# Performance work log

Hardware: AMD Instinct MI355X
Metric: run time of the kernel (lower is better)

Reference implementation:

```python
"""Hybrid bidirectional encoder trunk of DEPTH layers with parallel head groups (Hymba-style).

Each layer: x <- x + W_out( concat[ RMSNorm_A(A(h)) * silu(g_A), RMSNorm_B(B(h)) * silu(g_B) ] ),
with h = RMSNorm(x) and all q/k/v/gate columns from ONE combined input projection of h.
  A: grouped-query attention, per-head RMS-normalised q/k, 2-D axial rotary positions
     (row = t // GRID_W, col = t % GRID_W), dense bidirectional, swept in 128-query blocks.
  B: LongNet-style dilated sliding-window attention, centred (window, dilation) patterns
     (128,1), (512,4), (2048,16), keys gathered by stride, ALiBi distance penalty, the three
     pattern outputs merged per position weighted by their softmax denominators.
Final RMSNorm.
Inputs: x (BATCH, SEQ, D_MODEL) float32 plus stacked per-layer weights.
Output: (BATCH, SEQ, D_MODEL).
"""
import jax, jax.numpy as jnp
from jax import lax
import numpy as np

D_MODEL = 2048
BATCH = 2
SEQ = 8192
DEPTH = 4

HEAD_DIM = 128
A_HEADS = 8
A_KV_HEADS = 2
A_GROUP = A_HEADS // A_KV_HEADS
B_HEADS = 8
D_A = A_HEADS * HEAD_DIM
D_B = B_HEADS * HEAD_DIM
KV_DIM = A_KV_HEADS * HEAD_DIM
D_MIX = D_A + D_B
D_IN = 2 * D_A + 2 * KV_DIM + 4 * D_B
GRID_W = 64
AXIS_DIM = HEAD_DIM // 2
ROPE_THETA = 10000.0
Q_BLOCK = 128
DILATED_PATTERNS = ((128, 1), (512, 4), (2048, 16))
MAX_REACH = 1024
ALIBI_SLOPES = (2.0 ** -np.arange(1, B_HEADS + 1)).astype(np.float32)
SCALE = HEAD_DIM ** -0.5
EPS = 1e-6
NEG_INF = -1e30


def rms_norm(x, w):
    xf = x.astype(jnp.float32)
    y = xf * lax.rsqrt(jnp.mean(xf * xf, axis=-1, keepdims=True) + EPS)
    return (y * w.astype(jnp.float32)).astype(x.dtype)


def axial_rope_tables(T):
    rows = T // GRID_W
    row = jnp.broadcast_to(jnp.arange(rows, dtype=jnp.float32)[:, None], (rows, GRID_W)).reshape(-1)
    col = jnp.broadcast_to(jnp.arange(GRID_W, dtype=jnp.float32)[None, :], (rows, GRID_W)).reshape(-1)
    inv_freq = ROPE_THETA ** (-jnp.arange(0, AXIS_DIM, 2, dtype=jnp.float32) / AXIS_DIM)
    ang_r = row[:, None] * inv_freq[None, :]
    ang_c = col[:, None] * inv_freq[None, :]
    return (jnp.cos(ang_r), jnp.sin(ang_r), jnp.cos(ang_c), jnp.sin(ang_c))


def rotate_axis(x, cos, sin):
    x1, x2 = jnp.split(x, 2, axis=-1)
    return jnp.concatenate([x1 * cos - x2 * sin, x1 * sin + x2 * cos], axis=-1)


def apply_axial_rope(x, tables):
    cr, sr, cc, sc = tables
    xf = x.astype(jnp.float32)
    out = jnp.concatenate([rotate_axis(xf[..., :AXIS_DIM], cr, sr),
                           rotate_axis(xf[..., AXIS_DIM:], cc, sc)], axis=-1)
    return out.astype(x.dtype)


def axial_gqa(q, k, v, q_gain, k_gain, tables):
    B_, T = q.shape[0], q.shape[1]
    nb = T // Q_BLOCK
    q = apply_axial_rope(rms_norm(q, q_gain).transpose(0, 2, 1, 3), tables)
    k = apply_axial_rope(rms_norm(k, k_gain).transpose(0, 2, 1, 3), tables)
    v = v.transpose(0, 2, 1, 3)
    qb = jnp.moveaxis(q.reshape(B_, A_KV_HEADS, A_GROUP, nb, Q_BLOCK, HEAD_DIM), 3, 0)

    def one_block(qblk):
        s = jnp.einsum('bkgqd,bksd->bkgqs', qblk, k, preferred_element_type=jnp.float32) * SCALE
        p = jax.nn.softmax(s, axis=-1).astype(v.dtype)
        return jnp.einsum('bkgqs,bksd->bkgqd', p, v)

    o = lax.map(one_block, qb)
    o = jnp.moveaxis(o, 0, 3).reshape(B_, A_HEADS, T, HEAD_DIM)
    return o.transpose(0, 2, 1, 3).reshape(B_, T, D_A)


def dilated_attention(q, k, v):
    B_, T = q.shape[0], q.shape[1]
    nb = T // Q_BLOCK
    q = q.transpose(0, 2, 1, 3)
    pad = ((0, 0), (0, 0), (MAX_REACH, MAX_REACH), (0, 0))
    kp = jnp.pad(k.transpose(0, 2, 1, 3), pad)
    vp = jnp.pad(v.transpose(0, 2, 1, 3), pad)
    span = Q_BLOCK + 2 * MAX_REACH
    qb = jnp.moveaxis(q.reshape(B_, B_HEADS, nb, Q_BLOCK, HEAD_DIM), 2, 0)

    patterns = []
    for w, d in DILATED_PATTERNS:
        n = w // (2 * d)
        offs = (np.arange(-n, n + 1) * d).astype(np.int32)
        idx = np.arange(Q_BLOCK, dtype=np.int32)[:, None] + MAX_REACH + offs[None, :]
        bias = -ALIBI_SLOPES[:, None, None] * np.abs(offs).astype(np.float32)[None, None, :]
        patterns.append((offs, idx, bias))

    def one_block(args):
        blk, qblk = args
        t0 = blk * Q_BLOCK
        kc = lax.dynamic_slice_in_dim(kp, t0, span, axis=2)
        vc = lax.dynamic_slice_in_dim(vp, t0, span, axis=2)
        outs, lses = [], []
        for offs, idx, bias in patterns:
            kg = kc[:, :, idx, :]
            vg = vc[:, :, idx, :]
            pos = t0 + jnp.arange(Q_BLOCK)[:, None] + offs[None, :]
            valid = (pos >= 0) & (pos < T)
            s = jnp.einsum('bhqd,bhqjd->bhqj', qblk, kg, preferred_element_type=jnp.float32) * SCALE + bias
            s = jnp.where(valid, s, NEG_INF)
            lse = jax.nn.logsumexp(s, axis=-1, keepdims=True)
            p = jnp.exp(s - lse).astype(vg.dtype)
            outs.append(jnp.einsum('bhqj,bhqjd->bhqd', p, vg, preferred_element_type=jnp.float32))
            lses.append(lse)
        wts = jax.nn.softmax(jnp.stack(lses, axis=0), axis=0)
        o = jnp.sum(wts * jnp.stack(outs, axis=0), axis=0)
        return o.astype(qblk.dtype)

    o = lax.map(one_block, (jnp.arange(nb), qb))
    o = jnp.moveaxis(o, 0, 2).reshape(B_, B_HEADS, T, HEAD_DIM)
    return o.transpose(0, 2, 1, 3).reshape(B_, T, D_B)


def setup_inputs(seed: int = 0) -> dict:
    key = jax.random.key(seed)
    ks = jax.random.split(key, 9)
    f32 = jnp.float32
    x = jax.random.normal(ks[0], (BATCH, SEQ, D_MODEL), f32)
    norm_w = 1.0 + 0.02 * jax.random.normal(ks[1], (DEPTH, D_MODEL), f32)
    w_in = jax.random.normal(ks[2], (DEPTH, D_MODEL, D_IN), f32) * D_MODEL ** -0.5
    q_norm_a = 1.0 + 0.02 * jax.random.normal(ks[3], (DEPTH, HEAD_DIM), f32)
    k_norm_a = 1.0 + 0.02 * jax.random.normal(ks[4], (DEPTH, HEAD_DIM), f32)
    out_norm_a = 1.0 + 0.02 * jax.random.normal(ks[5], (DEPTH, D_A), f32)
    out_norm_b = 1.0 + 0.02 * jax.random.normal(ks[6], (DEPTH, D_B), f32)
    w_out = jax.random.normal(ks[7], (DEPTH, D_MIX, D_MODEL), f32) * D_MIX ** -0.5
    final_norm = 1.0 + 0.02 * jax.random.normal(ks[8], (D_MODEL,), f32)
    return {'x': x, 'norm_w': norm_w, 'w_in': w_in, 'q_norm_a': q_norm_a, 'k_norm_a': k_norm_a,
            'out_norm_a': out_norm_a, 'out_norm_b': out_norm_b, 'w_out': w_out, 'final_norm': final_norm}


def reference(x, norm_w, w_in, q_norm_a, k_norm_a, out_norm_a, out_norm_b, w_out, final_norm):
    B_, T, _ = x.shape
    tables = axial_rope_tables(T)
    splits = [int(s) for s in np.cumsum([D_A, KV_DIM, KV_DIM, D_A, D_B, D_B, D_B])]
    for l in range(DEPTH):
        h = rms_norm(x, norm_w[l])
        proj = h @ w_in[l]
        q_a, k_a, v_a, g_a, q_b, k_b, v_b, g_b = jnp.split(proj, splits, axis=-1)
        y_a = axial_gqa(q_a.reshape(B_, T, A_HEADS, HEAD_DIM),
                        k_a.reshape(B_, T, A_KV_HEADS, HEAD_DIM),
                        v_a.reshape(B_, T, A_KV_HEADS, HEAD_DIM),
                        q_norm_a[l], k_norm_a[l], tables)
        y_b = dilated_attention(q_b.reshape(B_, T, B_HEADS, HEAD_DIM),
                                k_b.reshape(B_, T, B_HEADS, HEAD_DIM),
                                v_b.reshape(B_, T, B_HEADS, HEAD_DIM))
        y = jnp.concatenate([rms_norm(y_a, out_norm_a[l]) * jax.nn.silu(g_a),
                             rms_norm(y_b, out_norm_b[l]) * jax.nn.silu(g_b)], axis=-1)
        x = x + y @ w_out[l]
    return rms_norm(x, final_norm)
```

## Files before the change

kernel.hip:

```cpp
#include <hip/hip_runtime.h>
#include <hip/hip_bf16.h>
#include <hip/hip_cooperative_groups.h>
#include <cstdio>
#include <cstdint>
namespace cg = cooperative_groups;

#ifndef MK_DUP
#define MK_DUP 0
#endif
#define DUPREP(k) for (int rep_ = 0; rep_ < 1 + ((MK_DUP >> (k)) & 1); ++rep_)
#ifndef MK_ONE_LAUNCH
#define MK_ONE_LAUNCH 1
#endif

constexpr int BATCH = 2, T = 8192, DM = 2048, DEPTH = 4, HD = 128, DA = 1024, DB = 1024, DIN = 6656, M = BATCH * T;
constexpr int C_QA = 0, C_KA = 1024, C_VA = 1280, C_GA = 1536, C_QB = 2560, C_KB = 3584, C_VB = 4608, C_GB = 5632;
constexpr int H_QA = 0, H_KA = 8, H_VA = 10, H_GA = 12, H_QB = 20, H_KB = 28, H_VB = 36, H_GB = 44;
constexpr float EPS = 1e-6f;
__device__ __forceinline__ int otid() { int t = threadIdx.x; asm volatile("" : "+v"(t)); return t; }

namespace pg8 {
#define PG8_LAS __attribute__((address_space(3)))
typedef unsigned short bf16_t;
typedef short bf16x8 __attribute__((ext_vector_type(8)));
// ... 185 lines not shown
            PG8_LDA(At, 0, 1); PG8_STAGE(PG8_SA(0, 0), a2, voffA);
            PG8_BAR; PG8_WAIT_L(0); PG8_MMA(1, 0, At, B0); PG8_BAR; PG8_SCHED;
            PG8_STAGE(PG8_SB(0, 1), b2 + hstep, voffB);
            PG8_WAIT_V(6); PG8_BAR; PG8_MMA(1, 1, At, B1); PG8_BAR;
            PG8_LDB(B0, 1, 0); PG8_SCHED; PG8_LDA(At, 1, 0); PG8_STAGE(PG8_SA(0, 1), a2 + hstep, voffA);
            PG8_WAIT_L(8); PG8_BAR; PG8_WAIT_L(0); PG8_MMA(0, 0, At, B0); PG8_BAR; PG8_SCHED;
            PG8_LDB(B1, 1, 1); PG8_STAGE(PG8_SB(1, 0), b3, voffB);
            PG8_BAR; PG8_WAIT_L(0); PG8_MMA(0, 1, At, B1); PG8_BAR;
            PG8_LDA(At, 1, 1); PG8_STAGE(PG8_SA(1, 0), a3, voffA);
            PG8_BAR; PG8_WAIT_L(0); PG8_MMA(1, 0, At, B0); PG8_BAR; PG8_SCHED;
            PG8_STAGE(PG8_SB(1, 1), b3 + hstep, voffB);
            PG8_WAIT_V(6); PG8_BAR; PG8_MMA(1, 1, At, B1); PG8_BAR;
            }
        }
        if constexpr (ALIGN_EPI) { if (wr == 0) PG8_BAR; }
        if constexpr (!Epi::AFTER_DRAIN) { E(acc, cur, wr, wc, fr, fq); S.done(cur); }
        if (!has_next) break;
#pragma unroll
        for (int a = 0; a < 2; ++a)
#pragma unroll
            for (int b = 0; b < 2; ++b)
#pragma unroll
                for (int m = 0; m < 4; ++m)
#pragma unroll
                    for (int n = 0; n < 2; ++n) acc[a][b][m][n] = (f32x4){0.f, 0.f, 0.f, 0.f};
        cur = nxt; cA = nA; cB = nB; ++ui;
        if constexpr (ALIGN_EPI) { if (wr == 1) PG8_BAR; }
    }
    PG8_WAIT_V(0);
    if constexpr (!ALIGN_EPI) { if (wr == 0) PG8_BAR; }
    PG8_BAR;
    if constexpr (Epi::AFTER_DRAIN) { E.fused(acc, cur, wr, wc, fr, fq, lds, wid, lane); S.done(cur); }
#undef PG8_SA
#undef PG8_SB
#undef PG8_STAGE
#undef PG8_LDA
#undef PG8_LDB
#undef PG8_MMA
#undef PG8_WAIT_V
#undef PG8_WAIT_L
#undef PG8_BAR
#undef PG8_SCHED
}
}
#define PG8_SP2 true
#define PG8_ALIGN true
namespace att {
using bf16 = __hip_bfloat16;
constexpr int D = 128, NW = 8, QBLK = 32, KVBLK = 64;
constexpr float SCALE = 0.088388347648318440f;
constexpr float THR = 8.f;
constexpr size_t SHM_V = KVBLK * D * 2, SHM_K = KVBLK * D * 2, SHM_ATTN = 2 * SHM_V + 2 * SHM_K + NW * 64 * 4;
using bf16x8 = __attribute__((ext_vector_type(8))) short;
using s16x4  = __attribute__((ext_vector_type(4))) short;
using f32x16 = __attribute__((ext_vector_type(16))) float;
using f32x8  = __attribute__((ext_vector_type(8))) float;
using u32x4  = __attribute__((ext_vector_type(4))) unsigned;
#define KSWZ(row, colB) ((row) * 256 + ((colB) ^ (((row) & 7) << 4)))
#define SBAR() __builtin_amdgcn_sched_barrier(0)
__device__ __forceinline__ int crow(int r, int hi) { return (r & 3) + 8 * (r >> 2) + 4 * hi; }
__device__ __forceinline__ unsigned cvtpk(float lo, float hi) {
  unsigned r; asm volatile("v_cvt_pk_bf16_f32 %0, %1, %2" : "=v"(r) : "v"(lo), "v"(hi)); return r;
}
template <typename TIn> struct Stage;
template <> struct Stage<bf16>  { using T = bf16x8;
  __device__ static __forceinline__ T ld8(const bf16* p) { return *reinterpret_cast<const bf16x8*>(p); }
  __device__ static __forceinline__ bf16x8 tobf(T x) { return x; } };
template <> struct Stage<float> { using T = f32x8;
  __device__ static __forceinline__ T ld8(const float* p) { return *reinterpret_cast<const f32x8*>(p); }
  __device__ static __forceinline__ bf16x8 tobf(T x) {
    u32x4 w = {cvtpk(x[0], x[1]), cvtpk(x[2], x[3]), cvtpk(x[4], x[5]), cvtpk(x[6], x[7])}; return *reinterpret_cast<bf16x8*>(&w); } };

__device__ __forceinline__ void partialSM(f32x16& p0, f32x16& p1, float& m_reg, float& mn, float& alpha) {
  constexpr float C = SCALE * 1.4426950408889634f;
  float pmax = p0[0]; for (int r = 1; r < 16; ++r) pmax = fmaxf(pmax, p0[r]); for (int r = 0; r < 16; ++r) pmax = fmaxf(pmax, p1[r]);
  { auto rr = __builtin_amdgcn_permlane32_swap(__float_as_uint(pmax), __float_as_uint(pmax), false, false);
    pmax = fmaxf(__uint_as_float(rr[0]), __uint_as_float(rr[1])); }
  if (__builtin_expect(__all(pmax - m_reg <= THR / SCALE), 1)) { mn = m_reg; alpha = 1.f; }
  else { mn = fmaxf(m_reg, pmax); alpha = __builtin_amdgcn_exp2f((m_reg - mn) * C); m_reg = mn; }
  float mnC = -mn * C;
  for (int r = 0; r < 16; ++r) p0[r] = fmaf(p0[r], C, mnC); for (int r = 0; r < 16; ++r) p1[r] = fmaf(p1[r], C, mnC);
  for (int r = 0; r < 16; ++r) p0[r] = __builtin_amdgcn_exp2f(p0[r]);
}
__device__ __forceinline__ void finishSM(f32x16& p0, f32x16& p1, float alpha, float& l_reg, bf16x8& pa0, bf16x8& pa1, bf16x8& pa2, bf16x8& pa3) {
  for (int r = 0; r < 16; ++r) p1[r] = __builtin_amdgcn_exp2f(p1[r]);
  float ps = 0; for (int r = 0; r < 16; ++r) ps += p0[r]; for (int r = 0; r < 16; ++r) ps += p1[r];
  { auto rr = __builtin_amdgcn_permlane32_swap(__float_as_uint(ps), __float_as_uint(ps), false, false);
    ps = __uint_as_float(rr[0]) + __uint_as_float(rr[1]); }
  l_reg = l_reg * alpha + ps;
#define PK4(P, BASE, OUT) do { unsigned a0 = cvtpk(P[BASE + 0], P[BASE + 1]), a1 = cvtpk(P[BASE + 2], P[BASE + 3]);   \
    unsigned b0 = cvtpk(P[BASE + 4], P[BASE + 5]), b1 = cvtpk(P[BASE + 6], P[BASE + 7]);                              \
    auto r0 = __builtin_amdgcn_permlane32_swap(a0, b0, false, false); auto r1 = __builtin_amdgcn_permlane32_swap(a1, b1, false, false); \
    u32x4 w = {r0[0], r1[0], r0[1], r1[1]}; OUT = *reinterpret_cast<bf16x8*>(&w); } while (0)
  PK4(p0, 0, pa0); PK4(p0, 8, pa1); PK4(p1, 0, pa2); PK4(p1, 8, pa3);
#undef PK4
}
__device__ __forceinline__ void qkt(f32x16& p0, f32x16& p1, const bf16* Ks, const bf16x8* qr, int r32, int hi) {
  p0 = f32x16{}; p1 = f32x16{};
  for (int d0 = 0; d0 < 8; ++d0) { int cb = (d0 * 16 + hi * 8) * 2;
    bf16x8 b0 = *reinterpret_cast<const bf16x8*>((const char*)Ks + KSWZ(r32, cb));
    bf16x8 b1 = *reinterpret_cast<const bf16x8*>((const char*)Ks + KSWZ(32 + r32, cb));
    p0 = __builtin_amdgcn_mfma_f32_32x32x16_bf16(b0, qr[d0], p0, 0, 0, 0);
    p1 = __builtin_amdgcn_mfma_f32_32x32x16_bf16(b1, qr[d0], p1, 0, 0, 0); }
}
__device__ __forceinline__ int v_st(int k, int c) { const int kk = (k & ~0xC) | ((k & 4) << 1) | ((k & 8) >> 1); return ((kk >> 3) * 4 + (c >> 5)) * 512 + ((kk & 7) * 32 + (c & 31)) * 2; }
__device__ __forceinline__ int v_rd_base(int lane) { return ((lane & 3) << 3) | (((lane >> 2) & 3) << 6) | (((lane >> 4) & 1) << 5) | (((lane >> 5) & 1) << 8); }
constexpr int v_rd_off(int d0, int ks, int half) { return d0 * 512 + ks * 4096 + half * 2048; }
template <int OFF> __device__ __forceinline__ s16x4 tr_read(int vb) {
  s16x4 r; asm volatile("ds_read_b64_tr_b16 %0, %1 offset:%2" : "=&v"(r) : "v"(vb), "i"(OFF) : "memory"); return r;
}
template <int D0> __device__ __forceinline__ void pv_one(f32x16& od, int vb, bf16x8 pa0, bf16x8 pa1, bf16x8 pa2, bf16x8 pa3) {
  const s16x4 l0 = tr_read<v_rd_off(D0, 0, 0)>(vb), h0 = tr_read<v_rd_off(D0, 0, 1)>(vb), l1 = tr_read<v_rd_off(D0, 1, 0)>(vb), h1 = tr_read<v_rd_off(D0, 1, 1)>(vb);
  const s16x4 l2 = tr_read<v_rd_off(D0, 2, 0)>(vb), h2 = tr_read<v_rd_off(D0, 2, 1)>(vb), l3 = tr_read<v_rd_off(D0, 3, 0)>(vb), h3 = tr_read<v_rd_off(D0, 3, 1)>(vb);
  asm volatile("s_waitcnt lgkmcnt(0)" ::: "memory"); SBAR();
#define PK(L, H) (bf16x8){L[0], L[1], L[2], L[3], H[0], H[1], H[2], H[3]}
  od = __builtin_amdgcn_mfma_f32_32x32x16_bf16(pa0, PK(l0, h0), od, 0, 0, 0);
  od = __builtin_amdgcn_mfma_f32_32x32x16_bf16(pa1, PK(l1, h1), od, 0, 0, 0);
  od = __builtin_amdgcn_mfma_f32_32x32x16_bf16(pa2, PK(l2, h2), od, 0, 0, 0);
  od = __builtin_amdgcn_mfma_f32_32x32x16_bf16(pa3, PK(l3, h3), od, 0, 0, 0);
#undef PK
}
__device__ __forceinline__ void pv_d0(f32x16* o, int vb, bf16x8 pa0, bf16x8 pa1, bf16x8 pa2, bf16x8 pa3) {
  pv_one<0>(o[0], vb, pa0, pa1, pa2, pa3); pv_one<1>(o[1], vb, pa0, pa1, pa2, pa3); pv_one<2>(o[2], vb, pa0, pa1, pa2, pa3); pv_one<3>(o[3], vb, pa0, pa1, pa2, pa3);
}
constexpr int crow0(int r) { return (r & 3) + 8 * (r >> 2); }
constexpr float LOG2E = 1.4426950408889634f;
__device__ __forceinline__ void partialSM_dil(f32x16& p0, f32x16& p1, float& m_reg, float& mn, float& alpha, float dq, float dlo, float dhi, float nslopeC) {
  constexpr float C = SCALE * LOG2E;
#pragma unroll
  for (int r = 0; r < 16; ++r) {
    const float d0 = dq + (float)crow0(r), d1 = d0 + 32.f;
    const float t0 = fmaf(p0[r], C, nslopeC * fabsf(d0)), t1 = fmaf(p1[r], C, nslopeC * fabsf(d1));
    p0[r] = (d0 >= dlo && d0 <= dhi) ? t0 : -1e30f;
    p1[r] = (d1 >= dlo && d1 <= dhi) ? t1 : -1e30f;
  }
  float pmax = p0[0];
#pragma unroll
  for (int r = 1; r < 16; ++r) pmax = fmaxf(pmax, p0[r]);
#pragma unroll
  for (int r = 0; r < 16; ++r) pmax = fmaxf(pmax, p1[r]);
  { auto rr = __builtin_amdgcn_permlane32_swap(__float_as_uint(pmax), __float_as_uint(pmax), false, false);
    pmax = fmaxf(__uint_as_float(rr[0]), __uint_as_float(rr[1])); }
  if (__builtin_expect(__all(pmax - m_reg <= THR * LOG2E), 1)) { mn = m_reg; alpha = 1.f; }
  else { mn = fmaxf(m_reg, pmax); alpha = __builtin_amdgcn_exp2f(m_reg - mn); m_reg = mn; }
#pragma unroll
  for (int r = 0; r < 16; ++r) { p0[r] = p0[r] - mn; p1[r] = p1[r] - mn; }
#pragma unroll
  for (int r = 0; r < 16; ++r) p0[r] = __builtin_amdgcn_exp2f(p0[r]);
}

template <bool DIL>
__device__ __forceinline__ void attn_body(const bf16* __restrict__ Qb, const bf16* __restrict__ Kh, const bf16* __restrict__ Vh, long qs, long ks,
                                          bf16* __restrict__ Ob, long os, float* __restrict__ lse_o, int lse_s, int i0, int nsub, float nslopeC, int seq, char* lds) {
  using St = Stage<bf16>;
  const int tid = otid(), wid = __builtin_amdgcn_readfirstlane(tid >> 6), lane = tid & 63, r32 = lane & 31, hi = lane >> 5;
  bf16* V_lds = (bf16*)lds; bf16* K_lds = (bf16*)(lds + 2 * SHM_V);
  float* ws = (float*)(lds + 2 * SHM_V + 2 * SHM_K) + wid * 64; float* li_l = ws; float* al_l = ws + 32;
  float m_reg = -1e30f, l_reg = 0; f32x16 o[4] = {}; bf16x8 qr[8];
  const bf16* Qw = Qb + (long)(wid * QBLK + r32) * qs + hi * 8;
#pragma unroll
  for (int d0 = 0; d0 < 8; ++d0) qr[d0] = St::ld8(Qw + d0 * 16);
  const int sr = tid >> 4, sc = (tid & 15) * 8, vst0 = v_st(sr, sc), vst1 = v_st(32 + sr, sc);
  const int vb0 = (int)(uintptr_t)V_lds + v_rd_base(lane);
  constexpr int SDEPTH = 1;
  struct { typename St::T vs0, vs1, ks0, ks1; } sr_[SDEPTH];
  const int kb = DIL ? i0 - 64 : 0;
#define KROW(k) (DIL ? (long)min(max(kb + (k), 0), nsub - 1) : (long)(k))
#define SLOAD(i, k0) do { const long ra_ = KROW((k0) + sr) * ks + sc, rb_ = KROW((k0) + 32 + sr) * ks + sc; \
    sr_[i].vs0 = St::ld8(&Vh[ra_]); sr_[i].vs1 = St::ld8(&Vh[rb_]); sr_[i].ks0 = St::ld8(&Kh[ra_]); sr_[i].ks1 = St::ld8(&Kh[rb_]); } while (0)
#define SWRITE(b, i) do { *(bf16x8*)((char*)V_lds + (b) * SHM_V + vst0) = St::tobf(sr_[i].vs0);          \
    *(bf16x8*)((char*)V_lds + (b) * SHM_V + vst1) = St::tobf(sr_[i].vs1); int kc = sc * 2;               \
    *(bf16x8*)((char*)K_lds + (b) * SHM_K + KSWZ(sr, kc)) = St::tobf(sr_[i].ks0);                       \
    *(bf16x8*)((char*)K_lds + (b) * SHM_K + KSWZ(32 + sr, kc)) = St::tobf(sr_[i].ks1); } while (0)
#define SWAIT() do { if constexpr (SDEPTH == 2) asm volatile("s_waitcnt vmcnt(4)" ::: "memory"); else asm volatile("s_waitcnt vmcnt(0)" ::: "memory"); } while (0)
#define RESC(a) do { if (__any((a) < 1.f)) { if (hi == 0) al_l[r32] = (a); asm volatile("s_waitcnt lgkmcnt(0)" ::: "memory"); \
    for (int d = 0; d < 4; ++d) for (int r = 0; r < 16; ++r) o[d][r] *= al_l[crow(r, hi)]; } } while (0)
#define PSM(P0, P1, MN, AL, jt) do { if constexpr (DIL) { const int t_ = otid(), iq_ = (t_ >> 6) * QBLK + (t_ & 31), hi_ = (t_ >> 5) & 1; \
      partialSM_dil(P0, P1, m_reg, MN, AL, (float)(-64 - iq_ + 4 * hi_ + 64 * (jt)), fmaxf(-64.f, (float)(-(i0 + iq_))), fminf(64.f, (float)(nsub - 1 - (i0 + iq_))), nslopeC); } \
    else partialSM(P0, P1, m_reg, MN, AL); } while (0)
  f32x16 pA0, pA1, pB0, pB1; float mnA, mnB, alA, alB; bf16x8 pa0, pa1, pa2, pa3; const int NT = DIL ? 6 : seq / KVBLK;
  constexpr int SE = 0, SO = SDEPTH - 1;
  SLOAD(SE, 0); asm volatile("s_waitcnt vmcnt(0)" ::: "memory"); SWRITE(0, SE); __syncthreads();
  qkt(pA0, pA1, K_lds, qr, r32, hi); PSM(pA0, pA1, mnA, alA, 0);
  SLOAD(SO, KVBLK); if constexpr (SDEPTH == 2) { if (2 < NT) SLOAD(SE, 2 * KVBLK); }
  SWAIT(); SWRITE(1, SO); __syncthreads();
  for (int j = 1; j + 1 < NT; j += 2) {
    SBAR(); qkt(pB0, pB1, (bf16*)((char*)K_lds + SHM_K), qr, r32, hi);
    finishSM(pA0, pA1, alA, l_reg, pa0, pa1, pa2, pa3); SBAR();
    SLOAD(SO, (j + SDEPTH) * KVBLK); SBAR();
    pv_d0(o, vb0, pa0, pa1, pa2, pa3); PSM(pB0, pB1, mnB, alB, j);
    __syncthreads(); SWAIT(); SWRITE(0, SE);
    RESC(alB); __syncthreads();
    SBAR(); qkt(pA0, pA1, K_lds, qr, r32, hi);
    finishSM(pB0, pB1, alB, l_reg, pa0, pa1, pa2, pa3); SBAR();
    if (SDEPTH == 1 || j + 3 < NT) SLOAD(SE, (j + 1 + SDEPTH) * KVBLK); SBAR();
    pv_d0(o, vb0 + (int)SHM_V, pa0, pa1, pa2, pa3); PSM(pA0, pA1, mnA, alA, j + 1);
    __syncthreads(); SWAIT(); SWRITE(1, SO);
    RESC(alA); __syncthreads();
  }
  SBAR(); qkt(pB0, pB1, (bf16*)((char*)K_lds + SHM_K), qr, r32, hi);
  finishSM(pA0, pA1, alA, l_reg, pa0, pa1, pa2, pa3); SBAR();
  pv_d0(o, vb0, pa0, pa1, pa2, pa3); PSM(pB0, pB1, mnB, alB, NT - 1);
  __syncthreads(); RESC(alB);
  finishSM(pB0, pB1, alB, l_reg, pa0, pa1, pa2, pa3); SBAR();
  pv_d0(o, vb0 + (int)SHM_V, pa0, pa1, pa2, pa3);
  if (hi == 0) li_l[r32] = l_reg; asm volatile("s_waitcnt lgkmcnt(0)" ::: "memory");
  if constexpr (DIL) { if (hi == 0) lse_o[(long)(wid * QBLK + r32) * lse_s] = m_reg + __log2f(l_reg); }
  float rli[16];
#pragma unroll
  for (int r = 0; r < 16; ++r) rli[r] = __builtin_amdgcn_rcpf(li_l[crow(r, hi)]);
  bf16* Ow = Ob + (long)(wid * QBLK) * os;
#pragma unroll
  for (int r = 0; r < 16; ++r) { const int orow = crow(r, hi);
#pragma unroll
    for (int d0 = 0; d0 < 4; ++d0) Ow[(long)orow * os + d0 * 32 + r32] = __float2bfloat16(o[d0][r] * rli[r]); }
  __syncthreads();
#undef KROW
#undef SLOAD
#undef SWRITE
#undef SWAIT
#undef RESC
#undef PSM
}
}

#define GAS __attribute__((address_space(1)))
#define LAS __attribute__((address_space(3)))
typedef unsigned short bf16_t;
typedef unsigned v4u __attribute__((ext_vector_type(4)));
typedef unsigned v2u __attribute__((ext_vector_type(2)));
typedef float f32x4 __attribute__((ext_vector_type(4)));
#define LDS_WAIT() asm volatile("s_waitcnt lgkmcnt(0)" ::: "memory")

constexpr size_t MiB = 1u << 20;
constexpr size_t WS_W1T = 0;
constexpr size_t WS_W2T = 104 * MiB;
constexpr size_t WS_H = 136 * MiB;
constexpr size_t WS_PROJ = 200 * MiB;
constexpr size_t WS_YA = 408 * MiB;
constexpr size_t WS_YB = 440 * MiB;
constexpr size_t WS_LSE = 536 * MiB;
constexpr size_t WS_ROPE = 538 * MiB;
constexpr size_t WS_XB = 540 * MiB;
constexpr size_t WS_ROWSQ = 604 * MiB;
constexpr size_t WS_END = 616 * MiB;
static_assert((size_t)DEPTH * DIN * DM * 2 <= WS_W2T - WS_W1T && (size_t)M * DIN * 2 <= WS_YA - WS_PROJ && (size_t)3 * M * DB * 2 <= WS_LSE - WS_YB, "ws map");
constexpr int LDS_BYTES = 147456;
constexpr int N_PHASES = 2 + 5 * DEPTH;

__device__ __forceinline__ unsigned f2bf(float f) { unsigned u = __builtin_bit_cast(unsigned, f); return (u + 0x7fffu + ((u >> 16) & 1u)) >> 16; }
__device__ __forceinline__ unsigned pk2(float lo, float hi) { return f2bf(lo) | (f2bf(hi) << 16); }
__device__ __forceinline__ float bflo(unsigned w) { return __uint_as_float(w << 16); }
__device__ __forceinline__ float bfhi(unsigned w) { return __uint_as_float(w & 0xffff0000u); }
__device__ __forceinline__ float wave_sum(float v) {
#pragma unroll
    for (int o = 1; o < 64; o <<= 1) v += __shfl_xor(v, o);
    return v;
}

__device__ const float INV_FREQ[32] = {1.000000000e+00f, 7.498942614e-01f, 5.623413324e-01f, 4.216965139e-01f, 3.162277639e-01f, 2.371373773e-01f, 1.778279394e-01f, 1.333521307e-01f,
    1.000000015e-01f, 7.498941571e-02f, 5.623413250e-02f, 4.216965288e-02f, 3.162277490e-02f, 2.371373773e-02f, 1.778279431e-02f, 1.333521493e-02f,
    9.999999776e-03f, 7.498941850e-03f, 5.623413250e-03f, 4.216964822e-03f, 3.162277630e-03f, 2.371373586e-03f, 1.778279431e-03f, 1.333521446e-03f,
    1.000000047e-03f, 7.498942432e-04f, 5.623413017e-04f, 4.216965172e-04f, 3.162277571e-04f, 2.371373703e-04f, 1.778279402e-04f, 1.333521504e-04f};

__device__ __forceinline__ void sincos_acc(float a, float& s, float& c) {
    const double x = (double)a, kd = __builtin_rint(x * 0.63661977236758134308);
    const int k = (int)kd; const double r = x - kd * 1.57079632679489661923, r2 = r * r;
    const double sp = r * (1.0 + r2 * (-1.0 / 6 + r2 * (1.0 / 120 + r2 * (-1.0 / 5040 + r2 * (1.0 / 362880 + r2 * (-1.0 / 39916800 + r2 * (1.0 / 6227020800.0)))))));
    const double cp = 1.0 + r2 * (-0.5 + r2 * (1.0 / 24 + r2 * (-1.0 / 720 + r2 * (1.0 / 40320 + r2 * (-1.0 / 3628800 + r2 * (1.0 / 479001600.0 + r2 * (-1.0 / 87178291200.0)))))));
    const int q = k & 3;
    const double sv = (q == 0) ? sp : (q == 1) ? cp : (q == 2) ? -sp : -cp, cv = (q == 0) ? cp : (q == 1) ? -sp : (q == 2) ? -cp : sp;
    s = (float)sv; c = (float)cv;
}

__device__ __forceinline__ void p0_transpose_item(const float* W, int K, int N, bf16_t* WT, LAS float* scr, int item, int lane, const float* kscale) {
    const int nblk = N / 32, kb = item / nblk, nb = item % nblk, k0 = 64 * kb, n0 = 32 * nb;
#pragma unroll 8
    for (int i = 0; i < 32; ++i) { const int kk = 2 * i + (lane >> 5); scr[kk * 33 + (lane & 31)] = W[(size_t)(k0 + kk) * N + n0 + (lane & 31)] * (kscale ? kscale[k0 + kk] : 1.0f); }
    LDS_WAIT(); asm volatile("" ::: "memory");
    const int c = lane & 7;
#pragma unroll
    for (int j = 0; j < 4; ++j) { const int n = (lane >> 3) + 8 * j; const LAS float* s = scr + (8 * c) * 33 + n;
        v4u o; o.x = pk2(s[0 * 33], s[1 * 33]); o.y = pk2(s[2 * 33], s[3 * 33]); o.z = pk2(s[4 * 33], s[5 * 33]); o.w = pk2(s[6 * 33], s[7 * 33]);
        *(v4u*)(WT + (size_t)(n0 + n) * K + k0 + 8 * c) = o; }
    LDS_WAIT(); asm volatile("" ::: "memory");
}

#define XB_TMO      128
#define XB_XCNT(j)  (256  + 64 * (j))
#define XB_XSUB(j)  (1280 + 64 * (j))
#define XB_XGEN(j)  (2304 + 64 * (j))
#define XB_TOP      3328
#define XB_TOPGEN   3392
#define XCD_BAR_WORDS 3456
#define XB_SPIN_CAP (1u << 18)

__device__ __forceinline__ unsigned xb_ld(unsigned* p)              { return __hip_atomic_load(p, __ATOMIC_RELAXED, __HIP_MEMORY_SCOPE_AGENT); }
__device__ __forceinline__ unsigned xb_add(unsigned* p, unsigned v) { return __hip_atomic_fetch_add(p, v, __ATOMIC_RELAXED, __HIP_MEMORY_SCOPE_AGENT); }
__device__ __forceinline__ unsigned xb_xcc_id() { return (unsigned)__builtin_amdgcn_s_getreg((3 << 11) | 20) & 0xFu; }
#define XB_SPIN(cond, bar) do { unsigned _sp = 0; while (cond) { __builtin_amdgcn_s_sleep(1); \
    if ((++_sp & 255u) == 0u) { if (xb_ld(&(bar)[XB_TMO])) break; if (_sp > XB_SPIN_CAP) { atomicAdd(&(bar)[XB_TMO], 1u); break; } } } } while (0)

struct XcdBarrier {
    unsigned* bar; unsigned x;
    volatile LAS unsigned* st;
};

__device__ __forceinline__ XcdBarrier xcd_barrier_post(unsigned* bar, volatile LAS unsigned* st) {
    XcdBarrier b; b.bar = bar; b.x = xb_xcc_id(); b.st = st;
    if (threadIdx.x == 0) (void)xb_add(&bar[XB_XCNT(b.x)], 1u);
    return b;
}
__device__ __forceinline__ void xcd_barrier_complete(unsigned* bar, unsigned x, unsigned& nloc, unsigned& nx) {
    const unsigned G = gridDim.x * gridDim.y * gridDim.z;
    unsigned sum, cnt, mine, sp = 0u;
    for (;;) {
        sum = 0u; cnt = 0u; mine = 0u;
#pragma unroll
        for (unsigned j = 0; j < 16; ++j) { const unsigned c = xb_ld(&bar[XB_XCNT(j)]); sum += c; cnt += (c > 0u) ? 1u : 0u; mine = (j == x) ? c : mine; }
        if (sum == G) break;
        __builtin_amdgcn_s_sleep(1);
        if ((++sp & 255u) == 0u) { if (xb_ld(&bar[XB_TMO])) break; if (sp > XB_SPIN_CAP) { atomicAdd(&bar[XB_TMO], 1u); break; } }
    }
    nloc = mine > 0u ? mine : 1u; nx = cnt > 0u ? cnt : 1u;
}

__device__ __forceinline__ void xcd_barrier(const XcdBarrier& b) {
    asm volatile("s_waitcnt vmcnt(0)" ::: "memory");
    __syncthreads();
    if (threadIdx.x == 0) {
        unsigned* bar = b.bar;
        __builtin_amdgcn_s_waitcnt(0);
        unsigned nloc = b.st[0], nx = b.st[1];
        if (nloc == 0u) { xcd_barrier_complete(bar, b.x, nloc, nx); b.st[0] = nloc; b.st[1] = nx; }
        const unsigned old = xb_add(&bar[XB_XSUB(b.x)], 1u);
        const unsigned gen = old / nloc;
        if (old + 1u == (gen + 1u) * nloc) {
            __builtin_amdgcn_fence(__ATOMIC_RELEASE, "agent");
            asm volatile("s_waitcnt vmcnt(0)" ::: "memory");
            const unsigned og = xb_add(&bar[XB_TOP], 1u);
            const unsigned tg = og / nx;
            if (og + 1u == (tg + 1u) * nx) xb_add(&bar[XB_TOPGEN], 1u);
            else XB_SPIN(xb_ld(&bar[XB_TOPGEN]) == tg, bar);
            __builtin_amdgcn_fence(__ATOMIC_ACQUIRE, "agent");
            xb_add(&bar[XB_XGEN(b.x)], 1u);
            asm volatile("s_waitcnt vmcnt(0)" ::: "memory");
        } else {
            XB_SPIN(xb_ld(&bar[XB_XGEN(b.x)]) == gen, bar);
            __builtin_amdgcn_fence(__ATOMIC_ACQUIRE, "agent");
            asm volatile("s_waitcnt vmcnt(0)" ::: "memory");
        }
    }
    __syncthreads();
}

constexpr size_t WS_CTL = 539 * MiB, CTL_BYTES = 16384;
constexpr int MISC_OFF = 131072 + 320;
struct Params { const float *x, *norm_w, *w_in, *qn, *kn, *ona, *onb, *w_out, *fnorm; float* out; unsigned char* ws; int ph_lo, ph_hi; };

__global__ void __launch_bounds__(512, 2) mk_fwd(Params p) {
    extern __shared__ __attribute__((aligned(16))) unsigned char lds[];
    volatile LAS unsigned* MISC = (volatile LAS unsigned*)((LAS unsigned char*)lds + MISC_OFF);
    if (threadIdx.x < 32) MISC[threadIdx.x] = 0u;
    __syncthreads();
    XcdBarrier bar = xcd_barrier_post((unsigned*)(p.ws + WS_CTL), MISC + 8);
    for (int ph = p.ph_lo; ph < p.ph_hi; ++ph) {
        const int tid = otid(), lane = tid & 63, wave = __builtin_amdgcn_readfirstlane(tid >> 6);
        int G = gridDim.x, bx = blockIdx.x; asm volatile("" : "+s"(G), "+s"(bx));
        const int vcu = (G % 8 == 0) ? (bx % 8) * (G / 8) + bx / 8 : bx;
        const int gw = vcu * 8 + wave, NGW = G * 8;
        size_t zoff = 0; asm volatile("" : "+s"(zoff));
        unsigned char* ws = p.ws + zoff;
        bf16_t* W1T = (bf16_t*)(ws + WS_W1T); bf16_t* W2T = (bf16_t*)(ws + WS_W2T); bf16_t* H = (bf16_t*)(ws + WS_H); bf16_t* PROJ = (bf16_t*)(ws + WS_PROJ);
        bf16_t* YA = (bf16_t*)(ws + WS_YA); bf16_t* YB = (bf16_t*)(ws + WS_YB); float* LSE = (float*)(ws + WS_LSE);
        float* RCOS = (float*)(ws + WS_ROPE); float* RSIN = RCOS + 192 * 32;
        bf16_t* XB = (bf16_t*)(ws + WS_XB); float* ROWSQ = (float*)(ws + WS_ROWSQ);
        if (ph == 0) {
            LAS float* scr = (LAS float*)((LAS unsigned char*)lds + wave * 16384);
            constexpr int I1 = (DM / 64) * (DIN / 32), I2 = (DM / 64) * (DM / 32), IL = I1 + I2;
            DUPREP(0) for (int it = gw; it < DEPTH * IL; it += NGW) {
                const int l = it / IL, r = it % IL;
                if (r < I1) p0_transpose_item(p.w_in + (size_t)l * DM * DIN, DM, DIN, W1T + (size_t)l * DIN * DM, scr, r, lane, p.norm_w + (size_t)l * DM);
                else p0_transpose_item(p.w_out + (size_t)l * DM * DM, DM, DM, W2T + (size_t)l * DM * DM, scr, r - I1, lane, nullptr);
            }
            for (int m = gw; m < M; m += NGW) {
                const f32x4* xr = (const f32x4*)(p.x + (size_t)m * DM) + lane; v2u* o8 = (v2u*)(XB + (size_t)m * DM) + lane; float sq = 0.f;
#pragma unroll
                for (int j = 0; j < 8; ++j) { const f32x4 v = xr[64 * j]; v2u w; w.x = pk2(v.x, v.y); w.y = pk2(v.z, v.w); o8[64 * j] = w;
                    const float r0 = bflo(w.x), r1 = bfhi(w.x), r2 = bflo(w.y), r3 = bfhi(w.y); sq += (r0 * r0 + r1 * r1) + (r2 * r2 + r3 * r3); }
                sq = wave_sum(sq); if (lane < 32) ROWSQ[(size_t)m * 32 + lane] = (lane == 0) ? sq : 0.f;
            }
            for (int i = gw * 64 + lane; i < 192 * 32; i += NGW * 64) {
                const int pos = i >> 5, f = i & 31; const float pv = (float)(pos < 128 ? pos : pos - 128);
                float s, c; sincos_acc(pv * INV_FREQ[f], s, c); RCOS[i] = c; RSIN[i] = s;
            }
        } else if (ph == N_PHASES - 1) {
            for (int m = gw; m < M; m += NGW) {
                f32x4* xr = (f32x4*)(p.out + (size_t)m * DM) + lane; const f32x4* wr_ = (const f32x4*)p.fnorm + lane; const v2u* xb8 = (const v2u*)(XB + (size_t)m * DM) + lane;
                const float rstd = 1.0f / sqrtf(wave_sum(lane < 32 ? ROWSQ[((size_t)DEPTH * M + m) * 32 + lane] : 0.f) * (1.0f / DM) + EPS);
#pragma unroll
                for (int j = 0; j < 8; ++j) { const v2u w = xb8[64 * j]; const f32x4 v = {bflo(w.x), bfhi(w.x), bflo(w.y), bfhi(w.y)}; xr[64 * j] = v * rstd * wr_[64 * j]; }
            }
        } else {
            const int l = (ph - 1) / 5, st = (ph - 1) % 5 + 1;
            if (st == 1) {
                pg8::Gemm g{XB, W1T + (size_t)l * DIN * DM, M, DIN, DM}; pg8::StaticOrder S; S.init(M, DIN, G, bx);
                pg8::EpiHeadMajor E{PROJ, M, ROWSQ + (size_t)l * M * 32, 1.0f / DM, EPS};
#ifndef MK_NO_G1
                DUPREP(2) pg8::gemm_phase<pg8::EpiHeadMajor, pg8::StaticOrder, PG8_ALIGN, PG8_SP2>((PG8_LAS unsigned char*)lds, g, S, E);
#endif
            } else if (st == 2) {
                const float* qg = p.qn + l * HD; const float* kg = p.kn + l * HD;
                for (int it = gw; it < M * 10 / 4; it += NGW) {
                    const int g = it * 4 + (lane >> 4), row = g / 10, hs = g - row * 10;
                    const int j = lane & 15, half = j >> 3, jj = j & 7, e = half * 64 + 4 * jj;
                    bf16_t* pp = PROJ + ((size_t)hs * M + row) * HD + e;
                    const v2u a = *(const v2u*)pp, b = *(const v2u*)(pp + 32);
                    float x1[4] = {bflo(a.x), bfhi(a.x), bflo(a.y), bfhi(a.y)}, x2[4] = {bflo(b.x), bfhi(b.x), bflo(b.y), bfhi(b.y)};
                    float ss = 0.f;
#pragma unroll
                    for (int i = 0; i < 4; ++i) ss += x1[i] * x1[i] + x2[i] * x2[i];
                    ss += __shfl_xor(ss, 1); ss += __shfl_xor(ss, 2); ss += __shfl_xor(ss, 4); ss += __shfl_xor(ss, 8);
                    const float rstd = 1.0f / sqrtf(ss * (1.0f / HD) + EPS);
                    const float* gn = (hs < 8) ? qg : kg;
                    const f32x4 g1 = *(const f32x4*)(gn + e), g2 = *(const f32x4*)(gn + e + 32);
                    const int t = row & (T - 1), pos = half ? 128 + (t & 63) : (t >> 6);
                    const f32x4 cs = *(const f32x4*)(RCOS + pos * 32 + 4 * jj), sn = *(const f32x4*)(RSIN + pos * 32 + 4 * jj);
                    float o1[4], o2[4];
#pragma unroll
                    for (int i = 0; i < 4; ++i) { const float y1 = x1[i] * rstd * g1[i], y2 = x2[i] * rstd * g2[i]; o1[i] = y1 * cs[i] - y2 * sn[i]; o2[i] = y1 * sn[i] + y2 * cs[i]; }
                    v2u w1, w2; w1.x = pk2(o1[0], o1[1]); w1.y = pk2(o1[2], o1[3]); w2.x = pk2(o2[0], o2[1]); w2.y = pk2(o2[2], o2[3]);
                    *(v2u*)pp = w1; *(v2u*)(pp + 32) = w2;
                }
#ifndef MK_NO_DIL
                DUPREP(3) for (int u = vcu; u < 1536; u += G) {
                    const int pt = u >> 9, rem = u & 511, b = rem >> 8, h = (rem >> 5) & 7, w = rem & 31;
                    const int d = (pt == 0) ? 1 : (pt == 1) ? 4 : 16, res = w & (d - 1), blk = w / d, i0 = blk * 256, nsub = T / d;
                    const float slope = __builtin_amdgcn_exp2f(-(float)(h + 1));
                    const float nslopeC = -slope * (float)d * att::LOG2E;
                    const size_t tok0 = (size_t)b * T + res;
                    const att::bf16* Pb = (const att::bf16*)PROJ + ((size_t)h * M + tok0) * HD;
                    const long rs = (long)d * HD;
                    att::attn_body<true>(Pb + (size_t)H_QB * M * HD + (long)i0 * rs, Pb + (size_t)H_KB * M * HD, Pb + (size_t)H_VB * M * HD, rs, rs,
                                         (att::bf16*)YB + ((size_t)pt * M + tok0 + (size_t)i0 * d) * DB + h * HD, (long)d * DB,
                                         LSE + ((size_t)pt * M + tok0 + (size_t)i0 * d) * 8 + h, d * 8, i0, nsub, nslopeC, 0, (char*)lds);
                }
#endif
            } else if (st == 3) {
#ifndef MK_NO_DENSE
                DUPREP(4) for (int u = vcu; u < 512; u += G) {
                    const int combo = u >> 7, b = combo >> 1, kvh = combo & 1, h = kvh * 4 + ((u >> 5) & 3), qb = u & 31;
                    const att::bf16* Pb = (const att::bf16*)PROJ + (size_t)b * T * HD;
                    att::attn_body<false>(Pb + ((size_t)(H_QA + h) * M + qb * 256) * HD, Pb + (size_t)(H_KA + kvh) * M * HD, Pb + (size_t)(H_VA + kvh) * M * HD, HD, HD,
                                          (att::bf16*)YA + ((size_t)b * T + qb * 256) * DA + h * HD, DA, nullptr, 0, 0, 0, 0.f, T, (char*)lds);
                }
#endif
            } else if (st == 4) {
                const float* wa = p.ona + (size_t)l * DA; const float* wb = p.onb + (size_t)l * DB;
                DUPREP(5) for (int m = gw; m < M; m += NGW) {
                    float ya[2][8], yb[2][8]; float ssa = 0.f, ssb = 0.f;
#pragma unroll
                    for (int j = 0; j < 2; ++j) { const int c = lane + 64 * j, hh = c >> 4;
                        const v4u a = *(const v4u*)(YA + (size_t)m * DA + 8 * c);
                        ya[j][0] = bflo(a.x); ya[j][1] = bfhi(a.x); ya[j][2] = bflo(a.y); ya[j][3] = bfhi(a.y); ya[j][4] = bflo(a.z); ya[j][5] = bfhi(a.z); ya[j][6] = bflo(a.w); ya[j][7] = bfhi(a.w);
                        const float l0 = LSE[((size_t)0 * M + m) * 8 + hh], l1 = LSE[((size_t)1 * M + m) * 8 + hh], l2 = LSE[((size_t)2 * M + m) * 8 + hh];
                        const float mx = fmaxf(l0, fmaxf(l1, l2)); const float e0 = __builtin_amdgcn_exp2f(l0 - mx), e1 = __builtin_amdgcn_exp2f(l1 - mx), e2 = __builtin_amdgcn_exp2f(l2 - mx);
                        const float inv = 1.0f / (e0 + e1 + e2); const float w0 = e0 * inv, w1 = e1 * inv, w2 = e2 * inv;
                        const v4u b0 = *(const v4u*)(YB + ((size_t)0 * M + m) * DB + 8 * c), b1 = *(const v4u*)(YB + ((size_t)1 * M + m) * DB + 8 * c), b2 = *(const v4u*)(YB + ((size_t)2 * M + m) * DB + 8 * c);
                        yb[j][0] = w0 * bflo(b0.x) + w1 * bflo(b1.x) + w2 * bflo(b2.x); yb[j][1] = w0 * bfhi(b0.x) + w1 * bfhi(b1.x) + w2 * bfhi(b2.x);
                        yb[j][2] = w0 * bflo(b0.y) + w1 * bflo(b1.y) + w2 * bflo(b2.y); yb[j][3] = w0 * bfhi(b0.y) + w1 * bfhi(b1.y) + w2 * bfhi(b2.y);
                        yb[j][4] = w0 * bflo(b0.z) + w1 * bflo(b1.z) + w2 * bflo(b2.z); yb[j][5] = w0 * bfhi(b0.z) + w1 * bfhi(b1.z) + w2 * bfhi(b2.z);
                        yb[j][6] = w0 * bflo(b0.w) + w1 * bflo(b1.w) + w2 * bflo(b2.w); yb[j][7] = w0 * bfhi(b0.w) + w1 * bfhi(b1.w) + w2 * bfhi(b2.w);
#pragma unroll
                        for (int i = 0; i < 8; ++i) { ssa += ya[j][i] * ya[j][i]; ssb += yb[j][i] * yb[j][i]; } }
                    const float ra = 1.0f / sqrtf(wave_sum(ssa) * (1.0f / DA) + EPS), rb = 1.0f / sqrtf(wave_sum(ssb) * (1.0f / DB) + EPS);
#pragma unroll
                    for (int j = 0; j < 2; ++j) { const int c = lane + 64 * j;
                        const v4u ga = *(const v4u*)(PROJ + ((size_t)(H_GA + (c >> 4)) * M + m) * HD + 8 * (c & 15)), gb = *(const v4u*)(PROJ + ((size_t)(H_GB + (c >> 4)) * M + m) * HD + 8 * (c & 15));
                        const float gaf[8] = {bflo(ga.x), bfhi(ga.x), bflo(ga.y), bfhi(ga.y), bflo(ga.z), bfhi(ga.z), bflo(ga.w), bfhi(ga.w)};
                        const float gbf[8] = {bflo(gb.x), bfhi(gb.x), bflo(gb.y), bfhi(gb.y), bflo(gb.z), bfhi(gb.z), bflo(gb.w), bfhi(gb.w)};
                        const f32x4 wa0 = *(const f32x4*)(wa + 8 * c), wa1 = *(const f32x4*)(wa + 8 * c + 4), wb0 = *(const f32x4*)(wb + 8 * c), wb1 = *(const f32x4*)(wb + 8 * c + 4);
                        float za[8], zb[8];
#pragma unroll
                        for (int i = 0; i < 8; ++i) { const float wai = i < 4 ? wa0[i & 3] : wa1[i & 3], wbi = i < 4 ? wb0[i & 3] : wb1[i & 3];
                            const float sa = gaf[i] / (1.0f + __expf(-gaf[i])), sb = gbf[i] / (1.0f + __expf(-gbf[i]));
                            za[i] = ya[j][i] * ra * wai * sa; zb[i] = yb[j][i] * rb * wbi * sb; }
                        v4u oa, ob; oa.x = pk2(za[0], za[1]); oa.y = pk2(za[2], za[3]); oa.z = pk2(za[4], za[5]); oa.w = pk2(za[6], za[7]);
                        ob.x = pk2(zb[0], zb[1]); ob.y = pk2(zb[2], zb[3]); ob.z = pk2(zb[4], zb[5]); ob.w = pk2(zb[6], zb[7]);
                        *(v4u*)(H + (size_t)m * DM + 8 * c) = oa; *(v4u*)(H + (size_t)m * DM + DA + 8 * c) = ob; }
                }
            } else {
                pg8::Gemm g{H, W2T + (size_t)l * DM * DM, M, DM, DM}; pg8::StaticOrder S; S.init(M, DM, G, bx);
                pg8::EpiResF32 E{XB, ROWSQ + (size_t)(l + 1) * M * 32, DM};
#ifndef MK_NO_G2
                pg8::gemm_phase<pg8::EpiResF32, pg8::StaticOrder, PG8_ALIGN, PG8_SP2>((PG8_LAS unsigned char*)lds, g, S, E);
#endif
            }
        }
        if (ph + 1 < p.ph_hi) { if (ph == 0) cg::this_grid().sync(); else xcd_barrier(bar); if (MK_DUP & 64) xcd_barrier(bar); }
    }
}

extern "C" void kernel_launch(void* const* d_in, const int* in_sizes, int n_in, void* d_out, int out_size, void* d_ws, size_t ws_size, hipStream_t stream) {
    static int grid = 0;
    if (grid == 0) {
        if (n_in != 9 || in_sizes[0] != M * DM || out_size != M * DM || ws_size < WS_END) { fprintf(stderr, "kernel_launch: unexpected shapes (n_in %d, ws %zu)\n", n_in, ws_size); grid = -1; return; }
        int dev = 0, cus = 0, per_cu = 0;
        hipGetDevice(&dev); hipDeviceGetAttribute(&cus, hipDeviceAttributeMultiprocessorCount, dev);
        if (hipFuncSetAttribute((const void*)mk_fwd, hipFuncAttributeMaxDynamicSharedMemorySize, LDS_BYTES) != hipSuccess) { fprintf(stderr, "kernel_launch: hipFuncSetAttribute failed\n"); grid = -1; return; }
        if (hipOccupancyMaxActiveBlocksPerMultiprocessor(&per_cu, (const void*)mk_fwd, 512, LDS_BYTES) != hipSuccess || per_cu < 1) per_cu = 1;
// ... 19 lines not shown
```

Baseline: 6.029 ms.

## Stream attention K/V tiles into LDS via direct global-to-LDS DMA with 4-deep ring

Replaces the register-staged K/V load-then-write path in the attention body with global_load_lds direct-to-LDS transfers into a 4-buffer ring, prefetching two tiles ahead and using counted vmcnt waits plus raw s_barrier instead of full __syncthreads. The dilated path is restructured so each wave only computes the three KV tiles that fall in its window while all waves cooperate on DMA. This is meant to remove VGPR staging, LDS write instructions and barrier stalls, and to overlap memory latency with compute. It grows LDS use (MISC offset moved) and relies on precise swizzled DMA address mapping and vmcnt accounting being correct.

```diff
diff --git a/kernel.hip b/kernel.hip
--- a/kernel.hip
+++ b/kernel.hip
@@ -361,58 +361,73 @@
 template <bool DIL>
 __device__ __forceinline__ void attn_body(const bf16* __restrict__ Qb, const bf16* __restrict__ Kh, const bf16* __restrict__ Vh, long qs, long ks,
                                           bf16* __restrict__ Ob, long os, float* __restrict__ lse_o, int lse_s, int i0, int nsub, float nslopeC, int seq, char* lds) {
+  typedef __attribute__((address_space(3))) unsigned lds_u32;
   using St = Stage<bf16>;
   const int tid = otid(), wid = __builtin_amdgcn_readfirstlane(tid >> 6), lane = tid & 63, r32 = lane & 31, hi = lane >> 5;
-  bf16* V_lds = (bf16*)lds; bf16* K_lds = (bf16*)(lds + 2 * SHM_V);
-  float* ws = (float*)(lds + 2 * SHM_V + 2 * SHM_K) + wid * 64; float* li_l = ws; float* al_l = ws + 32;
+  char* V_lds = lds + 4 * SHM_K; char* K_lds = lds;
+  float* ws = (float*)(lds + 4 * SHM_K + 4 * SHM_V) + wid * 64; float* li_l = ws; float* al_l = ws + 32;
   float m_reg = -1e30f, l_reg = 0; f32x16 o[4] = {}; bf16x8 qr[8];
   const bf16* Qw = Qb + (long)(wid * QBLK + r32) * qs + hi * 8;
 #pragma unroll
   for (int d0 = 0; d0 < 8; ++d0) qr[d0] = St::ld8(Qw + d0 * 16);
-  const int sr = tid >> 4, sc = (tid & 15) * 8, vst0 = v_st(sr, sc), vst1 = v_st(32 + sr, sc);
   const int vb0 = (int)(uintptr_t)V_lds + v_rd_base(lane);
-  constexpr int SDEPTH = 1;
-  struct { typename St::T vs0, vs1, ks0, ks1; } sr_[SDEPTH];
   const int kb = DIL ? i0 - 64 : 0;
 #define KROW(k) (DIL ? (long)min(max(kb + (k), 0), nsub - 1) : (long)(k))
-#define SLOAD(i, k0) do { const long ra_ = KROW((k0) + sr) * ks + sc, rb_ = KROW((k0) + 32 + sr) * ks + sc; \
-    sr_[i].vs0 = St::ld8(&Vh[ra_]); sr_[i].vs1 = St::ld8(&Vh[rb_]); sr_[i].ks0 = St::ld8(&Kh[ra_]); sr_[i].ks1 = St::ld8(&Kh[rb_]); } while (0)
-#define SWRITE(b, i) do { *(bf16x8*)((char*)V_lds + (b) * SHM_V + vst0) = St::tobf(sr_[i].vs0);          \
-    *(bf16x8*)((char*)V_lds + (b) * SHM_V + vst1) = St::tobf(sr_[i].vs1); int kc = sc * 2;               \
-    *(bf16x8*)((char*)K_lds + (b) * SHM_K + KSWZ(sr, kc)) = St::tobf(sr_[i].ks0);                       \
-    *(bf16x8*)((char*)K_lds + (b) * SHM_K + KSWZ(32 + sr, kc)) = St::tobf(sr_[i].ks1); } while (0)
-#define SWAIT() do { if constexpr (SDEPTH == 2) asm volatile("s_waitcnt vmcnt(4)" ::: "memory"); else asm volatile("s_waitcnt vmcnt(0)" ::: "memory"); } while (0)
+  int krow[2], kcol[2], vrow[2], vcol[2];
+#pragma unroll
+  for (int i = 0; i < 2; ++i) { const int pc = 2 * wid + i;
+    krow[i] = pc * 4 + (lane >> 4); kcol[i] = (((lane & 15) ^ (krow[i] & 7)) << 3);
+    const int sub = pc * 2 + (lane >> 5), kk = ((sub >> 2) << 3) + ((lane & 31) >> 2);
+    vrow[i] = (kk & ~0xC) | ((kk & 4) << 1) | ((kk & 8) >> 1); vcol[i] = ((sub & 3) << 5) + ((lane & 3) << 3); }
+#define DMA(t, buf) do { _Pragma("unroll") for (int i_ = 0; i_ < 2; ++i_) { \
+      __builtin_amdgcn_global_load_lds((const unsigned*)(Kh + KROW((t) * KVBLK + krow[i_]) * ks + kcol[i_]), (lds_u32*)(K_lds + (buf) * SHM_K + (2 * wid + i_) * 1024), 16, 0, 0); \
+      __builtin_amdgcn_global_load_lds((const unsigned*)(Vh + KROW((t) * KVBLK + vrow[i_]) * ks + vcol[i_]), (lds_u32*)(V_lds + (buf) * SHM_V + (2 * wid + i_) * 1024), 16, 0, 0); } } while (0)
+#define ENDSTEP(j) do { if ((j) + 2 < NT) asm volatile("s_waitcnt vmcnt(4) lgkmcnt(0)\n\ts_barrier" ::: "memory"); else asm volatile("s_waitcnt vmcnt(0) lgkmcnt(0)\n\ts_barrier" ::: "memory"); } while (0)
 #define RESC(a) do { if (__any((a) < 1.f)) { if (hi == 0) al_l[r32] = (a); asm volatile("s_waitcnt lgkmcnt(0)" ::: "memory"); \
     for (int d = 0; d < 4; ++d) for (int r = 0; r < 16; ++r) o[d][r] *= al_l[crow(r, hi)]; } } while (0)
 #define PSM(P0, P1, MN, AL, jt) do { if constexpr (DIL) { const int t_ = otid(), iq_ = (t_ >> 6) * QBLK + (t_ & 31), hi_ = (t_ >> 5) & 1; \
       partialSM_dil(P0, P1, m_reg, MN, AL, (float)(-64 - iq_ + 4 * hi_ + 64 * (jt)), fmaxf(-64.f, (float)(-(i0 + iq_))), fminf(64.f, (float)(nsub - 1 - (i0 + iq_))), nslopeC); } \
     else partialSM(P0, P1, m_reg, MN, AL); } while (0)
+#define KBUF(j) ((const bf16*)(K_lds + ((j) & 3) * SHM_K))
+#define VBUF(j) (vb0 + ((j) & 3) * (int)SHM_V)
   f32x16 pA0, pA1, pB0, pB1; float mnA, mnB, alA, alB; bf16x8 pa0, pa1, pa2, pa3; const int NT = DIL ? 6 : seq / KVBLK;
-  constexpr int SE = 0, SO = SDEPTH - 1;
-  SLOAD(SE, 0); asm volatile("s_waitcnt vmcnt(0)" ::: "memory"); SWRITE(0, SE); __syncthreads();
-  qkt(pA0, pA1, K_lds, qr, r32, hi); PSM(pA0, pA1, mnA, alA, 0);
-  SLOAD(SO, KVBLK); if constexpr (SDEPTH == 2) { if (2 < NT) SLOAD(SE, 2 * KVBLK); }
-  SWAIT(); SWRITE(1, SO); __syncthreads();
+  DMA(0, 0); DMA(1, 1);
+  asm volatile("s_waitcnt vmcnt(4)\n\ts_barrier" ::: "memory");
+  if constexpr (DIL) {
+    const int rlo = wid >> 1;
+    for (int j = 0; j < NT; ++j) {
+      if (j + 2 < NT) DMA(j + 2, (j + 2) & 3);
+      if (j >= rlo && j <= rlo + 2) {
+        SBAR(); qkt(pA0, pA1, KBUF(j), qr, r32, hi);
+        PSM(pA0, pA1, mnA, alA, j); RESC(alA);
+        finishSM(pA0, pA1, alA, l_reg, pa0, pa1, pa2, pa3); SBAR();
+        pv_d0(o, VBUF(j), pa0, pa1, pa2, pa3);
+      }
+      if (j + 1 < NT) ENDSTEP(j);
+    }
+  } else {
+  if (2 < NT) DMA(2, 2);
+  qkt(pA0, pA1, KBUF(0), qr, r32, hi); PSM(pA0, pA1, mnA, alA, 0);
+  ENDSTEP(0);
   for (int j = 1; j + 1 < NT; j += 2) {
-    SBAR(); qkt(pB0, pB1, (bf16*)((char*)K_lds + SHM_K), qr, r32, hi);
+    if (j + 2 < NT) DMA(j + 2, (j + 2) & 3);
+    SBAR(); qkt(pB0, pB1, KBUF(j), qr, r32, hi);
     finishSM(pA0, pA1, alA, l_reg, pa0, pa1, pa2, pa3); SBAR();
-    SLOAD(SO, (j + SDEPTH) * KVBLK); SBAR();
-    pv_d0(o, vb0, pa0, pa1, pa2, pa3); PSM(pB0, pB1, mnB, alB, j);
-    __syncthreads(); SWAIT(); SWRITE(0, SE);
-    RESC(alB); __syncthreads();
-    SBAR(); qkt(pA0, pA1, K_lds, qr, r32, hi);
+    pv_d0(o, VBUF(j - 1), pa0, pa1, pa2, pa3); PSM(pB0, pB1, mnB, alB, j);
+    RESC(alB); ENDSTEP(j);
+    if (j + 3 < NT) DMA(j + 3, (j + 3) & 3);
+    SBAR(); qkt(pA0, pA1, KBUF(j + 1), qr, r32, hi);
     finishSM(pB0, pB1, alB, l_reg, pa0, pa1, pa2, pa3); SBAR();
-    if (SDEPTH == 1 || j + 3 < NT) SLOAD(SE, (j + 1 + SDEPTH) * KVBLK); SBAR();
-    pv_d0(o, vb0 + (int)SHM_V, pa0, pa1, pa2, pa3); PSM(pA0, pA1, mnA, alA, j + 1);
-    __syncthreads(); SWAIT(); SWRITE(1, SO);
-    RESC(alA); __syncthreads();
+    pv_d0(o, VBUF(j), pa0, pa1, pa2, pa3); PSM(pA0, pA1, mnA, alA, j + 1);
+    RESC(alA); ENDSTEP(j + 1);
   }
-  SBAR(); qkt(pB0, pB1, (bf16*)((char*)K_lds + SHM_K), qr, r32, hi);
+  SBAR(); qkt(pB0, pB1, KBUF(NT - 1), qr, r32, hi);
   finishSM(pA0, pA1, alA, l_reg, pa0, pa1, pa2, pa3); SBAR();
-  pv_d0(o, vb0, pa0, pa1, pa2, pa3); PSM(pB0, pB1, mnB, alB, NT - 1);
-  __syncthreads(); RESC(alB);
+  pv_d0(o, VBUF(NT - 2), pa0, pa1, pa2, pa3); PSM(pB0, pB1, mnB, alB, NT - 1);
+  RESC(alB);
   finishSM(pB0, pB1, alB, l_reg, pa0, pa1, pa2, pa3); SBAR();
-  pv_d0(o, vb0 + (int)SHM_V, pa0, pa1, pa2, pa3);
+  pv_d0(o, VBUF(NT - 1), pa0, pa1, pa2, pa3);
+  }
   if (hi == 0) li_l[r32] = l_reg; asm volatile("s_waitcnt lgkmcnt(0)" ::: "memory");
   if constexpr (DIL) { if (hi == 0) lse_o[(long)(wid * QBLK + r32) * lse_s] = m_reg + __log2f(l_reg); }
   float rli[16];
@@ -423,13 +438,14 @@
   for (int r = 0; r < 16; ++r) { const int orow = crow(r, hi);
 #pragma unroll
     for (int d0 = 0; d0 < 4; ++d0) Ow[(long)orow * os + d0 * 32 + r32] = __float2bfloat16(o[d0][r] * rli[r]); }
-  __syncthreads();
+  asm volatile("s_waitcnt lgkmcnt(0)\n\ts_barrier" ::: "memory");
 #undef KROW
-#undef SLOAD
-#undef SWRITE
-#undef SWAIT
+#undef DMA
+#undef ENDSTEP
 #undef RESC
 #undef PSM
+#undef KBUF
+#undef VBUF
 }
 }
 
@@ -564,7 +580,7 @@
 }
 
 constexpr size_t WS_CTL = 539 * MiB, CTL_BYTES = 16384;
-constexpr int MISC_OFF = 131072 + 320;
+constexpr int MISC_OFF = 147456 - 128;
 struct Params { const float *x, *norm_w, *w_in, *qn, *kn, *ona, *onb, *w_out, *fnorm; float* out; unsigned char* ws; int ph_lo, ph_hi; };
 
 __global__ void __launch_bounds__(512, 2) mk_fwd(Params p) {
```

Measured after the change: 5.913 ms. No clear change (-1.9%).
